# Performance work log

Hardware: AMD Instinct MI355X
Metric: run time of the kernel (lower is better)

Reference implementation:

```python
import math
import jax, jax.numpy as jnp
from jax import lax
import numpy as np

D_MODEL = 1024
BATCH = 8
SEQ = 2048
DEPTH = 1
DEC_BATCH = 128
DEC_SEQ = 1

D_MIX = D_MODEL
HG_WIDTH = D_MIX // 2
GDN_WIDTH = D_MIX - HG_WIDTH
HG_HEADS = 4
HG_KEY = 128
HG_VAL = HG_WIDTH // HG_HEADS
GDN_HEADS = 4
GDN_DK = 128
GDN_DV = GDN_WIDTH // GDN_HEADS
CONV_W = 4
CHUNK = 64
EPS = 1e-6

SPLITS = (HG_HEADS * HG_KEY, HG_HEADS * HG_KEY, HG_WIDTH, HG_WIDTH,
          GDN_HEADS * GDN_DK, GDN_HEADS * GDN_DK, GDN_WIDTH, GDN_WIDTH,
          GDN_HEADS, GDN_HEADS)
D_IN = sum(SPLITS)
SPLIT_POINTS = tuple(int(v) for v in np.cumsum(SPLITS)[:-1])
CONV_CH = 2 * GDN_HEADS * GDN_DK + GDN_WIDTH


def rmsnorm(x, w):
    x32 = x.astype(jnp.float32)
    y = x32 * lax.rsqrt(jnp.mean(x32 * x32, axis=-1, keepdims=True) + EPS)
    return (y * w.astype(jnp.float32)).astype(x.dtype)


def l2norm(x):
    return x * lax.rsqrt(jnp.sum(x * x, axis=-1, keepdims=True) + EPS)


def _chunks(a):
    B, T = a.shape[:2]
    a = a.reshape((B, T // CHUNK, CHUNK) + a.shape[2:])
    return jnp.moveaxis(jnp.moveaxis(a, 1, 0), 2, 3)


def _unchunks(o):
    n, B, H, C, V = o.shape
    return jnp.moveaxis(jnp.moveaxis(o, 0, 1), 3, 2).reshape(B, n * C, H, V)


def hgrn2_chunked(q, k, v, log_f, s0):
    causal = jnp.tril(jnp.ones((CHUNK, CHUNK), dtype=bool))

    def step(s, inp):
        qc, kc, vc, lfc = inp
        b = jnp.cumsum(lfc, axis=2)
        diff = b[:, :, :, None, :] - b[:, :, None, :, :]
        decay = jnp.exp(jnp.where(causal[:, :, None], diff, -jnp.inf))
        scores = jnp.einsum('bhtk,bhtsk,bhsk->bhts', qc, decay, kc)
        o = (jnp.einsum('bhts,bhsv->bhtv', scores, vc)
             + jnp.einsum('bhtk,bhkv->bhtv', qc * jnp.exp(b), s))
        b_last = b[:, :, -1:, :]
        s_new = (jnp.exp(b_last[:, :, 0, :])[..., None] * s
                 + jnp.einsum('bhsk,bhsv->bhkv', kc * jnp.exp(b_last - b), vc))
        return s_new, o

    s_fin, o = lax.scan(step, s0, (_chunks(q), _chunks(k), _chunks(v), _chunks(log_f)))
    return _unchunks(o), s_fin


def hgrn2_recurrent(q, k, v, log_f, s0):
    def step(s, inp):
        qt, kt, vt, lft = inp
        s = jnp.exp(lft)[..., None] * s + kt[..., None] * vt[:, :, None, :]
        return s, jnp.einsum('bhk,bhkv->bhv', qt, s)

    tm = lambda a: jnp.moveaxis(a, 1, 0)
    s_fin, o = lax.scan(step, s0, (tm(q), tm(k), tm(v), tm(log_f)))
    return jnp.moveaxis(o, 0, 1), s_fin


def gdn_chunked(q, k, v, beta, g, s0):
    causal = jnp.tril(jnp.ones((CHUNK, CHUNK), dtype=bool))
    strict = jnp.tril(jnp.ones((CHUNK, CHUNK), dtype=bool), k=-1)
    eye = jnp.eye(CHUNK, dtype=jnp.float32)
    V = v.shape[-1]

    def step(s, inp):
        qc, kc, vc, bc, gc = inp
        G = jnp.cumsum(gc, axis=-1)
        diff = G[..., :, None] - G[..., None, :]
        L = jnp.exp(jnp.where(causal, diff, -jnp.inf))
        kb = kc * bc[..., None]
        A = jnp.where(strict, jnp.einsum('bhtk,bhsk->bhts', kb, kc) * L, 0.0) + eye
        rhs = jnp.concatenate([vc * bc[..., None], kb * jnp.exp(G)[..., None]], axis=-1)
        sol = lax.linalg.triangular_solve(A, rhs, left_side=True, lower=True,
                                          unit_diagonal=True)
        u = sol[..., :V] - jnp.einsum('bhtk,bhkv->bhtv', sol[..., V:], s)
        attn = jnp.einsum('bhtk,bhsk->bhts', qc, kc) * L
        o = (jnp.einsum('bhtk,bhkv->bhtv', qc * jnp.exp(G)[..., None], s)
             + jnp.einsum('bhts,bhsv->bhtv', attn, u))
        G_last = G[..., -1:]
        s_new = (jnp.exp(G_last)[..., None] * s
                 + jnp.einsum('bhsk,bhsv->bhkv', kc * jnp.exp(G_last - G)[..., None], u))
        return s_new, o

    s_fin, o = lax.scan(step, s0, (_chunks(q), _chunks(k), _chunks(v),
                                   _chunks(beta), _chunks(g)))
    return _unchunks(o), s_fin


def gdn_recurrent(q, k, v, beta, g, s0):
    def step(s, inp):
        qt, kt, vt, bt, gt = inp
        s = jnp.exp(gt)[..., None, None] * s
        delta = (vt - jnp.einsum('bhk,bhkv->bhv', kt, s)) * bt[..., None]
        s = s + kt[..., None] * delta[:, :, None, :]
        return s, jnp.einsum('bhk,bhkv->bhv', qt, s)

    tm = lambda a: jnp.moveaxis(a, 1, 0)
    s_fin, o = lax.scan(step, s0, (tm(q), tm(k), tm(v), tm(beta), tm(g)))
    return jnp.moveaxis(o, 0, 1), s_fin


def hybrid_mixer(h, w_in, conv_w, lb, a_log, dt_bias, hg_norm, gdn_norm, w_out,
                 s_hg, s_gdn, conv_prev, chunked):
    f32 = jnp.float32
    B, T, _ = h.shape
    p = jnp.einsum('btd,de->bte', h, w_in).astype(f32)
    hq, hf, hi, hz, gq, gk, gv, gz, gb, ga = jnp.split(p, SPLIT_POINTS, axis=-1)

    fg = lb + (1.0 - lb) * jax.nn.sigmoid(hf)
    hg_q = hq.reshape(B, T, HG_HEADS, HG_KEY)
    hg_k = (1.0 - fg).reshape(B, T, HG_HEADS, HG_KEY)
    hg_lf = jnp.log(fg).reshape(B, T, HG_HEADS, HG_KEY)
    hg_v = hi.reshape(B, T, HG_HEADS, HG_VAL)

    qkv = jnp.concatenate([gq, gk, gv], axis=-1)
    padded = jnp.concatenate([conv_prev.astype(f32), qkv], axis=1)
    cw = conv_w.astype(f32)
    conv = sum(padded[:, j:j + T] * cw[j] for j in range(CONV_W))
    qkv_c = jax.nn.silu(conv)
    new_conv = padded[:, T:]
    cq, ck, cv = jnp.split(qkv_c, (GDN_HEADS * GDN_DK, 2 * GDN_HEADS * GDN_DK), axis=-1)
    gdn_q = l2norm(cq.reshape(B, T, GDN_HEADS, GDN_DK)) * (GDN_DK ** -0.5)
    gdn_k = l2norm(ck.reshape(B, T, GDN_HEADS, GDN_DK))
    gdn_v = cv.reshape(B, T, GDN_HEADS, GDN_DV)
    beta = jax.nn.sigmoid(gb)
    g = -jnp.exp(a_log.astype(f32)) * jax.nn.softplus(ga + dt_bias.astype(f32))

    s_hg = s_hg.astype(f32)
    s_gdn = s_gdn.astype(f32)
    if chunked:
        o_hg, s_hg_new = hgrn2_chunked(hg_q, hg_k, hg_v, hg_lf, s_hg)
        o_gdn, s_gdn_new = gdn_chunked(gdn_q, gdn_k, gdn_v, beta, g, s_gdn)
    else:
        o_hg, s_hg_new = hgrn2_recurrent(hg_q, hg_k, hg_v, hg_lf, s_hg)
        o_gdn, s_gdn_new = gdn_recurrent(gdn_q, gdn_k, gdn_v, beta, g, s_gdn)

    o_hg = rmsnorm(o_hg, hg_norm) * jax.nn.silu(hz.reshape(B, T, HG_HEADS, HG_VAL))
    o_gdn = rmsnorm(o_gdn, gdn_norm) * jax.nn.silu(gz.reshape(B, T, GDN_HEADS, GDN_DV))
    o = jnp.concatenate([o_hg.reshape(B, T, HG_WIDTH), o_gdn.reshape(B, T, GDN_WIDTH)], axis=-1)
    out = jnp.einsum('bte,ed->btd', o.astype(h.dtype), w_out)
    return out.astype(h.dtype), s_hg_new, s_gdn_new, new_conv


def setup_inputs(seed: int = 0) -> dict:
    key = jax.random.key(seed)
    ks = jax.random.split(key, 16)
    f32 = jnp.float32
    x_prompt = jax.random.normal(ks[0], (BATCH, SEQ, D_MODEL), f32)
    x_sample = jax.random.normal(ks[1], (DEC_BATCH, DEC_SEQ, D_MODEL), f32)
    state_hgrn = jax.random.normal(ks[2], (DEPTH, DEC_BATCH, HG_HEADS, HG_KEY, HG_VAL), f32) * 0.5
    state_gdn = jax.random.normal(ks[3], (DEPTH, DEC_BATCH, GDN_HEADS, GDN_DK, GDN_DV), f32) * (GDN_DK ** -0.5)
    state_gdn_conv = jax.random.normal(ks[4], (DEPTH, DEC_BATCH, CONV_W - 1, CONV_CH), f32)
    norm_w = 1.0 + 0.01 * jax.random.normal(ks[5], (DEPTH, D_MODEL), f32)
    w_in = jax.random.normal(ks[6], (DEPTH, D_MODEL, D_IN), f32) * (D_MODEL ** -0.5)
    hg_lb_logits = 0.1 * jax.random.normal(ks[7], (DEPTH + 1, HG_HEADS * HG_KEY), f32)
    conv_w = jax.random.normal(ks[8], (DEPTH, CONV_W, CONV_CH), f32) * (CONV_W ** -0.5)
    gdn_a_log = jnp.log(jax.random.uniform(ks[9], (DEPTH, GDN_HEADS), f32, 1.0, 16.0))
    dt = jnp.exp(jax.random.uniform(ks[10], (DEPTH, GDN_HEADS), f32, math.log(1e-3), math.log(1e-1)))
    gdn_dt_bias = dt + jnp.log(-jnp.expm1(-dt))
    hg_out_norm = 1.0 + 0.01 * jax.random.normal(ks[11], (DEPTH, HG_VAL), f32)
    gdn_out_norm = 1.0 + 0.01 * jax.random.normal(ks[12], (DEPTH, GDN_DV), f32)
    w_out = jax.random.normal(ks[13], (DEPTH, D_MIX, D_MODEL), f32) * (D_MIX ** -0.5)
    final_norm = 1.0 + 0.01 * jax.random.normal(ks[14], (D_MODEL,), f32)
    return {"x_prompt": x_prompt, "x_sample": x_sample,
            "state_hgrn": state_hgrn, "state_gdn": state_gdn, "state_gdn_conv": state_gdn_conv,
            "norm_w": norm_w, "w_in": w_in, "hg_lb_logits": hg_lb_logits, "conv_w": conv_w,
            "gdn_a_log": gdn_a_log, "gdn_dt_bias": gdn_dt_bias,
            "hg_out_norm": hg_out_norm, "gdn_out_norm": gdn_out_norm,
            "w_out": w_out, "final_norm": final_norm}


def reference(x_prompt, x_sample, state_hgrn, state_gdn, state_gdn_conv,
              norm_w, w_in, hg_lb_logits, conv_w, gdn_a_log, gdn_dt_bias,
              hg_out_norm, gdn_out_norm, w_out, final_norm):
    f32 = jnp.float32
    lower_bounds = jnp.cumsum(jax.nn.softmax(hg_lb_logits.astype(f32), axis=0), axis=0)
    hp, hs = x_prompt, x_sample
    p_hg, p_gdn, p_conv, s_hg_l, s_gdn_l, s_conv_l = [], [], [], [], [], []
    for l in range(DEPTH):
        lb = lower_bounds[l]
        z_hg = jnp.zeros((BATCH, HG_HEADS, HG_KEY, HG_VAL), f32)
        z_gdn = jnp.zeros((BATCH, GDN_HEADS, GDN_DK, GDN_DV), f32)
        z_conv = jnp.zeros((BATCH, CONV_W - 1, CONV_CH), f32)
        dp, a, b, c = hybrid_mixer(rmsnorm(hp, norm_w[l]), w_in[l], conv_w[l], lb,
                                   gdn_a_log[l], gdn_dt_bias[l], hg_out_norm[l],
                                   gdn_out_norm[l], w_out[l], z_hg, z_gdn, z_conv, True)
        hp = hp + dp
        p_hg.append(a.astype(x_prompt.dtype))
        p_gdn.append(b.astype(x_prompt.dtype))
        p_conv.append(c.astype(x_prompt.dtype))
        ds, a, b, c = hybrid_mixer(rmsnorm(hs, norm_w[l]), w_in[l], conv_w[l], lb,
                                   gdn_a_log[l], gdn_dt_bias[l], hg_out_norm[l],
                                   gdn_out_norm[l], w_out[l], state_hgrn[l], state_gdn[l],
                                   state_gdn_conv[l], False)
        hs = hs + ds
        s_hg_l.append(a.astype(state_hgrn.dtype))
        s_gdn_l.append(b.astype(state_gdn.dtype))
        s_conv_l.append(c.astype(state_gdn_conv.dtype))
    y_prompt = rmsnorm(hp, final_norm)
    y_sample = rmsnorm(hs, final_norm)
    new_hgrn_prompt = jnp.stack(p_hg, axis=0)
    new_gdn_prompt = jnp.stack(p_gdn, axis=0)
    new_conv_prompt = jnp.stack(p_conv, axis=0)
    new_hgrn_sample = jnp.stack(s_hg_l, axis=0)
    new_gdn_sample = jnp.stack(s_gdn_l, axis=0)
    new_conv_sample = jnp.stack(s_conv_l, axis=0)
    return (y_prompt, y_sample, new_hgrn_prompt, new_gdn_prompt, new_conv_prompt,
            new_hgrn_sample, new_gdn_sample, new_conv_sample)
```

## Files before the change

### kernel.hip

```cpp
#include <hip/hip_runtime.h>
#include <hip/hip_cooperative_groups.h>
#include <cstdio>
namespace cg = cooperative_groups;

#ifndef MEGA
#define MEGA 1
#define PROBE_GEMM 0
#define PROBE_SYNC 0
#define PROBE_G 0
#define DUP_MASK 0
#endif

typedef unsigned short u16;
using bf16x8 = __attribute__((ext_vector_type(8))) short;
using f32x4 = __attribute__((ext_vector_type(4))) float;
using u32x4 = __attribute__((ext_vector_type(4))) unsigned;
using u32x2 = __attribute__((ext_vector_type(2))) unsigned;

#define NTH 512
constexpr int MP = 16384, MS = 128, MT = 16512, DM = 1024, DIN = 4104, PQW = 2560;
constexpr float EPS = 1e-6f;
constexpr int LDK = 1088;
constexpr size_t LDS_BYTES = 139264;

// ... 293 lines not shown
#pragma unroll
          for (int n = 0; n < 4; ++n) {
            const int cc = cbase + n * 16 - 512;
            const f32x4 l0 = *(const f32x4*)(p.lb_logits + cc), l1 = *(const f32x4*)(p.lb_logits + 512 + cc);
#pragma unroll
            for (int e = 0; e < 4; ++e) lbv[n][e] = 1.f / (1.f + __expf(l1[e] - l0[e]));
          }
#pragma unroll
          for (int m = 0; m < 8; ++m)
#pragma unroll
            for (int n = 0; n < 4; ++n) {
              float v[4] = {acc[m][n][0], acc[m][n][1], acc[m][n][2], acc[m][n][3]};
              quad_transpose(v, lane2);
              f32x4 o;
#pragma unroll
              for (int e = 0; e < 4; ++e) o[e] = __logf(lbv[n][e] + (1.f - lbv[n][e]) * __builtin_amdgcn_rcpf(1.f + __expf(-v[e])));
              *(f32x4*)(LF + (size_t)(rbase + m * 16) * 512 + (cbase + n * 16 - 512)) = o;
            }
        } else {
          const bool gate = (sec == 3 || sec == 7);
          u16* dstb; int dstride, dcol;
          const int c0 = tn * 256 + (wid2 & 3) * 64;
          if (gate) { dstb = (u16*)(p.ws + W_GATES); dstride = 1024; dcol = sec == 3 ? c0 - 1536 : 512 + c0 - 3584; }
          else { dstb = (u16*)(p.ws + W_PQ); dstride = PQW; dcol = sec == 0 ? c0 : sec == 2 ? 512 + c0 - 1024 : 1024 + c0 - 2048; }
          char* ebuf = smem + STAGE_B + wid2 * 8192;
          const int wrow = (lane2 >> 4) * 4 + (lane2 & 3), wcol = (lane2 & 12);
          const int row00 = tm * 256 + (wid2 >> 2) * 128;
#pragma unroll
          for (int hf = 0; hf < 2; ++hf) {
#pragma unroll
            for (int m = 0; m < 4; ++m)
#pragma unroll
              for (int n = 0; n < 4; ++n) {
                float v[4] = {acc[hf * 4 + m][n][0], acc[hf * 4 + m][n][1], acc[hf * 4 + m][n][2], acc[hf * 4 + m][n][3]};
                if (gate) {
#pragma unroll
                  for (int e = 0; e < 4; ++e) v[e] = v[e] / (1.f + __expf(-v[e]));
                }
                quad_transpose(v, lane2);
                const int rl = m * 16 + wrow, cl = n * 16 + wcol;
                *(u32x2*)(ebuf + rl * 128 + ((cl * 2) ^ ((rl & 7) << 4))) = u32x2{pack2(v[0], v[1]), pack2(v[2], v[3])};
                if (sec >= 4 && sec <= 6) {
                  const int row = row00 + hf * 64 + rl, cc = c0 - 2048 + cl;
                  const int tt = row & 2047;
                  if (tt >= 2045) *(f32x4*)(p.out + O_CVP + (size_t)((row >> 11) * 3 + (tt - 2045)) * 1536 + cc) = f32x4{v[0], v[1], v[2], v[3]};
                }
              }
            asm volatile("s_waitcnt lgkmcnt(0)" ::: "memory");
#pragma unroll
            for (int i = 0; i < 8; ++i) {
              const int rl = i * 8 + (lane2 >> 3), ch = lane2 & 7;
              const u32x4 d = *(const u32x4*)(ebuf + rl * 128 + ((ch ^ (rl & 7)) << 4));
              *(u32x4*)(dstb + (size_t)(row00 + hf * 64 + rl) * dstride + dcol + ch * 8) = d;
            }
            asm volatile("s_waitcnt lgkmcnt(0)" ::: "memory");
          }
        }
      } else EPI_LOOP(0)
#undef EPI_LOOP
    }
  }
  const int nunits = MODE == 0 ? ntn * 16 : 0;
  int t3 = threadIdx.x;
  asm volatile("" : "+v"(t3));
  for (int u = bid; u < nunits; u += nb) {
    const int lane = t3 & 63, wid = t3 >> 6, fr = lane & 15, fq = lane >> 4;
    const u16* ar = A + (size_t)(MP + wid * 16 + fr) * LDK + fq * 8;
    const u16* br = Bt + (size_t)(u * 16 + fr) * LDK + fq * 8;
    f32x4 acc0 = {0.f, 0.f, 0.f, 0.f}, acc1 = {0.f, 0.f, 0.f, 0.f};
#pragma unroll 4
    for (int ks = 0; ks < 32; ks += 2) {
      const bf16x8 a0 = *(const bf16x8*)(ar + ks * 32), b0 = *(const bf16x8*)(br + ks * 32);
      const bf16x8 a1 = *(const bf16x8*)(ar + ks * 32 + 32), b1 = *(const bf16x8*)(br + ks * 32 + 32);
      acc0 = mfma16(a0, b0, acc0);
      acc1 = mfma16(a1, b1, acc1);
    }
    float v[4] = {acc0[0] + acc1[0], acc0[1] + acc1[1], acc0[2] + acc1[2], acc0[3] + acc1[3]};
    quad_transpose(v, lane);
    epi_store4<EPI, -1>(p, MP + wid * 16 + fq * 4 + (lane & 3), u * 16 + (fr & ~3), v);
  }
  __syncthreads();
}

#define RAW_BARRIER() do { asm volatile("s_waitcnt lgkmcnt(0)" ::: "memory"); __builtin_amdgcn_s_barrier(); asm volatile("" ::: "memory"); } while (0)
__device__ void hgrn_item(const Params& p, char* smem, int idx) {
  const int tid = opaque_tid(), lane = tid & 63, w = tid >> 6;
  const int lr = lane & 15, lq = lane >> 4;
  const int h = idx & 3, c = (idx >> 2) & 31, b = idx >> 7;
  const int r0 = b * 2048 + c * 64;
  const u16* PQ = (const u16*)(p.ws + W_PQ);
  const float* LF = (const float*)(p.ws + W_LF);
  u16* QS = (u16*)(p.ws + W_QS);
  u16* O0 = (u16*)(p.ws + W_H);
  u16* NB = (u16*)(p.out);
  float* DVEC = (float*)(p.ws + W_DVEC);
  u16* qt = (u16*)smem;
  u16* kt = qt + 64 * 136;
  u16* ktT = kt + 64 * 136;
  u16* vT = ktT + 128 * 72;
  u16* sc = vT + 128 * 72;
  float* ps = (float*)(sc + 64 * 72);
  const int col = tid & 127, part = tid >> 7;
  float lfv[16], bcum[16];
  {
    const float* lfp = LF + (size_t)(r0 + part * 16) * 512 + h * 128 + col;
#pragma unroll
    for (int i = 0; i < 16; ++i) lfv[i] = lfp[(size_t)i * 512];
    float run = 0.f;
#pragma unroll
    for (int i = 0; i < 16; ++i) { run += lfv[i]; bcum[i] = run; }
    ps[part * 128 + col] = run;
  }
  u16 qraw[16], vraw[16];
  {
    const u16* qp0 = PQ + (size_t)(r0 + part * 16) * PQW + h * 128 + col;
#pragma unroll
    for (int i = 0; i < 16; ++i) { qraw[i] = qp0[(size_t)i * PQW]; vraw[i] = qp0[(size_t)i * PQW + 512]; }
  }
  RAW_BARRIER();
  {
    float off = 0.f, blast = 0.f;
#pragma unroll
    for (int pp = 0; pp < 4; ++pp) { float t = ps[pp * 128 + col]; blast += t; if (pp < part) off += t; }
    u16* qsout = QS + ((size_t)idx * 64 + part * 16) * 128 + col;
#pragma unroll
    for (int i = 0; i < 16; ++i) {
      const float bb = bcum[i] + off;
      const int row = part * 16 + i;
      const float q = bf2f(qraw[i]);
      const u16 v = vraw[i];
      qsout[i * 128] = f2bf(q * __expf(bb));
      qt[row * 136 + col] = f2bf(q * __expf(bb - blast));
      const float kk = (1.f - __expf(lfv[i])) * __expf(blast - bb);
      const u16 kbv = f2bf(kk);
      kt[row * 136 + col] = kbv;
      ktT[col * 72 + row] = kbv;
      vT[col * 72 + row] = v;
    }
    if (part == 0) DVEC[idx * 128 + col] = __expf(blast);
  }
  RAW_BARRIER();
  {
    const int tr = w >> 1;
    bf16x8 a[4];
#pragma unroll
    for (int ks = 0; ks < 4; ++ks) a[ks] = frag(qt, tr * 16, 136, ks * 32, lane);
#pragma unroll
    for (int tci = 0; tci < 2; ++tci) {
      const int tc = (w & 1) * 2 + tci;
      f32x4 acc = {0.f, 0.f, 0.f, 0.f};
#pragma unroll
      for (int ks = 0; ks < 4; ++ks) acc = mfma16(a[ks], frag(kt, tc * 16, 136, ks * 32, lane), acc);
#pragma unroll
      for (int j = 0; j < 4; ++j) {
        const int t = tr * 16 + lq * 4 + j, s = tc * 16 + lr;
        sc[t * 72 + s] = f2bf(t >= s ? acc[j] : 0.f);
      }
    }
  }
  RAW_BARRIER();
  {
    const int tr = w >> 1;
    const bf16x8 a0 = frag(sc, tr * 16, 72, 0, lane), a1 = frag(sc, tr * 16, 72, 32, lane);
#pragma unroll
    for (int tci = 0; tci < 4; ++tci) {
      const int tc = (w & 1) * 4 + tci;
      f32x4 acc = {0.f, 0.f, 0.f, 0.f};
      acc = mfma16(a0, frag(vT, tc * 16, 72, 0, lane), acc);
      acc = mfma16(a1, frag(vT, tc * 16, 72, 32, lane), acc);
      {
        float v[4] = {acc[0], acc[1], acc[2], acc[3]};
        quad_transpose(v, lane);
        store4_bf16(O0 + ((size_t)idx * 64 + tr * 16 + lq * 4 + (lane & 3)) * 128 + tc * 16 + (lr & 12), v);
      }
    }
  }
  {
    const int tr = w;
    const bf16x8 a0 = frag(ktT, tr * 16, 72, 0, lane), a1 = frag(ktT, tr * 16, 72, 32, lane);
#pragma unroll
    for (int tc = 0; tc < 8; ++tc) {
      f32x4 acc = {0.f, 0.f, 0.f, 0.f};
      acc = mfma16(a0, frag(vT, tc * 16, 72, 0, lane), acc);
      acc = mfma16(a1, frag(vT, tc * 16, 72, 32, lane), acc);
      {
        float v[4] = {acc[0], acc[1], acc[2], acc[3]};
        quad_transpose(v, lane);
        store4_bf16(NB + ((size_t)idx * 128 + tr * 16 + lq * 4 + (lane & 3)) * 128 + tc * 16 + (lr & 12), v);
      }
    }
  }
  RAW_BARRIER();
}

template <int J>
struct SolveCol {
  static __device__ __forceinline__ void run(f32x4 (&x)[16], const f32x4 (&a)[16], const float* AT) {
    if constexpr (J < 63) {
      f32x4 an[16];
      if constexpr (J + 1 < 63) {
#pragma unroll
        for (int B = (J + 2) / 4; B < 16; ++B) an[B] = *(const f32x4*)(AT + (J + 1) * 64 + B * 4);
      }
      __builtin_amdgcn_sched_barrier(0);
      const float xj = x[J / 4][J % 4];
#pragma unroll
      for (int B = (J + 1) / 4; B < 16; ++B) x[B] -= a[B] * xj;
      __builtin_amdgcn_sched_barrier(0);
      SolveCol<J + 1>::run(x, an, AT);
    }
  }
};

__device__ void gdn_item(const Params& p, char* smem, int idx) {
  const int tid = opaque_tid(), lane = tid & 63, w = tid >> 6;
  const int lr = lane & 15, lq = lane >> 4;
  const int h = idx & 3, c = (idx >> 2) & 31, b = idx >> 7;
  const int r0 = b * 2048 + c * 64;
  const u16* PQ = (const u16*)(p.ws + W_PQ);
  const float* BETA = (const float*)(p.ws + W_BETA);
  const float* GDEC = (const float*)(p.ws + W_GDEC);
  u16* QS = (u16*)(p.ws + W_QS);
  u16* O0 = (u16*)(p.ws + W_H);
  u16* NB = (u16*)(p.out);
  u16* MNEG = (u16*)(p.ws + W_MNEG);
  float* DSC = (float*)(p.ws + W_DSC);
  u16* kb = (u16*)smem;
  u16* qb = kb + 64 * 136;
  u16* vS = qb + 64 * 136;
  float* Asol = (float*)(vS + 64 * 128);
  u16* attn = (u16*)(Asol + 64 * 64);
  u16* khT = attn + 64 * 72;
  u16* WT = khT + 128 * 72;
  u16* U0T = WT + 128 * 72;
  float* gc = (float*)(U0T + 128 * 72);
  float* bet = gc + 64;

  if (w == 0) {
    float g = GDEC[(size_t)(r0 + lane) * 4 + h];
#pragma unroll
    for (int o = 1; o < 64; o <<= 1) { float t = __shfl_up(g, o, 64); if (lane >= o) g += t; }
    gc[lane] = g;
    bet[lane] = BETA[(size_t)(r0 + lane) * 4 + h];
  }
  for (int rep_ = 0; rep_ < ((PROBE_G & 1) ? 2 : 1); ++rep_)
  {
    const int chq = 1024 + h * 128 + 2 * lane;
    const int cwq = h * 128 + 2 * lane;
    float cw[3][4][2];
#pragma unroll
    for (int ty = 0; ty < 3; ++ty)
#pragma unroll
      for (int j = 0; j < 4; ++j) {
        float2 t2 = *(const float2*)(p.conv_w + j * 1536 + ty * 512 + cwq);
        cw[ty][j][0] = t2.x; cw[ty][j][1] = t2.y;
      }
    float win[3][3][2];
    const int t0 = w * 8;
#pragma unroll
    for (int a = 0; a < 3; ++a) {
      const int rr = t0 - 3 + a;
      const bool valid = (c > 0) || (rr >= 0);
#pragma unroll
      for (int ty = 0; ty < 3; ++ty) {
        unsigned u = 0;
        if (valid) u = *(const unsigned*)(PQ + (ptrdiff_t)(r0 + rr) * PQW + chq + ty * 512);
        win[ty][a][0] = bf2f((u16)(u & 0xffff)); win[ty][a][1] = bf2f((u16)(u >> 16));
      }
    }
#pragma unroll
    for (int tt = 0; tt < 8; ++tt) {
      const int t = t0 + tt;
      float cv[3][2];
#pragma unroll
      for (int ty = 0; ty < 3; ++ty) {
        unsigned u = *(const unsigned*)(PQ + (size_t)(r0 + t) * PQW + chq + ty * 512);
        float c0 = bf2f((u16)(u & 0xffff)), c1 = bf2f((u16)(u >> 16));
        float s0 = cw[ty][0][0] * win[ty][0][0] + cw[ty][1][0] * win[ty][1][0] + cw[ty][2][0] * win[ty][2][0] + cw[ty][3][0] * c0;
        float s1 = cw[ty][0][1] * win[ty][0][1] + cw[ty][1][1] * win[ty][1][1] + cw[ty][2][1] * win[ty][2][1] + cw[ty][3][1] * c1;
        win[ty][0][0] = win[ty][1][0]; win[ty][0][1] = win[ty][1][1];
        win[ty][1][0] = win[ty][2][0]; win[ty][1][1] = win[ty][2][1];
        win[ty][2][0] = c0; win[ty][2][1] = c1;
        cv[ty][0] = siluf_(s0); cv[ty][1] = siluf_(s1);
      }
      float ssq = wave_sum(cv[0][0] * cv[0][0] + cv[0][1] * cv[0][1]);
      float ssk = wave_sum(cv[1][0] * cv[1][0] + cv[1][1] * cv[1][1]);
      const float rq = rsqrtf(ssq + EPS) * 0.08838834764831845f;
      const float rk = rsqrtf(ssk + EPS);
      *(unsigned*)(qb + t * 136 + 2 * lane) = pack2(cv[0][0] * rq, cv[0][1] * rq);
      *(unsigned*)(kb + t * 136 + 2 * lane) = pack2(cv[1][0] * rk, cv[1][1] * rk);
      *(unsigned*)(vS + t * 128 + 2 * lane) = pack2(cv[2][0], cv[2][1]);
    }
  }
  RAW_BARRIER();
  {
    const int which = w >> 2, tr = w & 3;
    const u16* Asrc = which ? qb : kb;
    bf16x8 a[4];
#pragma unroll
    for (int ks = 0; ks < 4; ++ks) a[ks] = frag(Asrc, tr * 16, 136, ks * 32, lane);
#pragma unroll
    for (int tc = 0; tc < 4; ++tc) {
      f32x4 acc = {0.f, 0.f, 0.f, 0.f};
#pragma unroll
      for (int ks = 0; ks < 4; ++ks) acc = mfma16(a[ks], frag(kb, tc * 16, 136, ks * 32, lane), acc);
#pragma unroll
      for (int j = 0; j < 4; ++j) {
        const int t = tr * 16 + lq * 4 + j, s = tc * 16 + lr;
        const float L = __expf(fminf(gc[t] - gc[s], 0.f));
        if (which == 0) Asol[s * 64 + t] = (t > s) ? bet[t] * acc[j] * L : 0.f;
        else attn[t * 72 + s] = f2bf((t >= s) ? acc[j] * L : 0.f);
      }
    }
  }
  RAW_BARRIER();
  for (int rep_ = 0; rep_ < ((PROBE_G & 2) ? 2 : 1); ++rep_) {
  if (tid < 256) {
    f32x4 x[16];
    if (tid < 128) {
#pragma unroll
      for (int s = 0; s < 64; ++s) { x[s >> 2][s & 3] = bf2f(vS[s * 128 + tid]) * bet[s]; if ((s & 7) == 7) __builtin_amdgcn_sched_barrier(0); }
    } else {
#pragma unroll
      for (int s = 0; s < 64; ++s) { x[s >> 2][s & 3] = bf2f(kb[s * 136 + tid - 128]) * bet[s] * __expf(gc[s]); if ((s & 7) == 7) __builtin_amdgcn_sched_barrier(0); }
    }
    {
      f32x4 a0[16];
#pragma unroll
      for (int B = 0; B < 16; ++B) a0[B] = *(const f32x4*)(Asol + B * 4);
      SolveCol<0>::run(x, a0, Asol);
    }
    u16* dst = (tid < 128) ? (U0T + tid * 72) : (WT + (tid - 128) * 72);
#pragma unroll
    for (int s8 = 0; s8 < 8; ++s8) {
      *(u32x4*)(dst + s8 * 8) = u32x4{pack2(x[2 * s8][0], x[2 * s8][1]), pack2(x[2 * s8][2], x[2 * s8][3]),
                                      pack2(x[2 * s8 + 1][0], x[2 * s8 + 1][1]), pack2(x[2 * s8 + 1][2], x[2 * s8 + 1][3])};
    }
  } else {
    const float glast = gc[63];
    const int e0 = tid - 256;
#pragma unroll 4
    for (int i = 0; i < 32; ++i) {
      const int e = e0 + 256 * i;
      const int s = e & 63, kd = e >> 6;
      khT[kd * 72 + s] = f2bf(bf2f(kb[s * 136 + kd]) * __expf(glast - gc[s]));
    }
  }
  RAW_BARRIER();
  }
  for (int rep_ = 0; rep_ < ((PROBE_G & 4) ? 2 : 1); ++rep_) {
  {
    const int tr = w & 3, half = w >> 2;
    const u16* Bsrc = half ? U0T : WT;
    const bf16x8 a0 = frag(attn, tr * 16, 72, 0, lane), a1 = frag(attn, tr * 16, 72, 32, lane);
#pragma unroll 2
    for (int tc = 0; tc < 8; ++tc) {
      f32x4 acc = {0.f, 0.f, 0.f, 0.f};
      acc = mfma16(a0, frag(Bsrc, tc * 16, 72, 0, lane), acc);
      acc = mfma16(a1, frag(Bsrc, tc * 16, 72, 32, lane), acc);
      {
        float v[4];
#pragma unroll
        for (int j = 0; j < 4; ++j) {
          const int t = tr * 16 + lq * 4 + j, n = tc * 16 + lr;
          v[j] = half == 0 ? bf2f(qb[t * 136 + n]) * __expf(gc[t]) - acc[j] : acc[j];
        }
        quad_transpose(v, lane);
        const size_t o = ((size_t)(1024 + idx) * 64 + tr * 16 + lq * 4 + (lane & 3)) * 128 + tc * 16 + (lr & 12);
        store4_bf16((half == 0 ? QS : O0) + o, v);
      }
    }
  }
  {
    const int tr = w;
    const bf16x8 a0 = frag(khT, tr * 16, 72, 0, lane), a1 = frag(khT, tr * 16, 72, 32, lane);
#pragma unroll 2
    for (int tc = 0; tc < 16; ++tc) {
      const u16* Bsrc = tc < 8 ? WT : U0T;
      const int tcc = tc & 7;
      f32x4 acc = {0.f, 0.f, 0.f, 0.f};
      acc = mfma16(a0, frag(Bsrc, tcc * 16, 72, 0, lane), acc);
      acc = mfma16(a1, frag(Bsrc, tcc * 16, 72, 32, lane), acc);
      {
        float v[4];
#pragma unroll
        for (int j = 0; j < 4; ++j) v[j] = tc < 8 ? -acc[j] : acc[j];
        quad_transpose(v, lane);
        const size_t o = (size_t)(tr * 16 + lq * 4 + (lane & 3)) * 128 + tcc * 16 + (lr & 12);
        store4_bf16((tc < 8 ? MNEG + (size_t)idx * 16384 : NB + (size_t)(1024 + idx) * 16384) + o, v);
      }
    }
  }
  }
// ... 254 lines not shown
  __syncthreads();
  {
    const int j = 2 + (tid >> 8), which = (tid >> 7) & 1, c = tid & 127;
    const float r = which == 0 ? rsqrtf(sc[j * 4 + 0] + EPS) * 0.08838834764831845f : rsqrtf(sc[j * 4 + 1] + EPS);
    vec[(j * 4 + which) * 128 + c] *= r;
  }
  __syncthreads();
  if (w < 2) {
    const int j = 2 + w;
    const float qk = wave_sum(vec[(j * 4 + 0) * 128 + lane] * vec[(j * 4 + 1) * 128 + lane] +
                              vec[(j * 4 + 0) * 128 + 64 + lane] * vec[(j * 4 + 1) * 128 + 64 + lane]);
    if (lane == 0) sc[j * 4 + 2] = qk;
  }
  __syncthreads();
  const int n = tid & 127, kp = tid >> 7;
  float cur[32], nxt[32];
  {
    const int it = bid, b = (it >> 2) & 127, h = it & 3;
    const float* S = p.state_hgrn + ((size_t)(b * 4 + h) * 128) * 128;
#pragma unroll
    for (int i = 0; i < 32; ++i) cur[i] = S[(kp * 32 + i) * 128 + n];
  }
#pragma unroll
  for (int j = 0; j < 4; ++j) {
    const int it = bid + 256 * j, b = (it >> 2) & 127, h = it & 3, row = MP + b;
    if (j < 3) {
      const int it2 = bid + 256 * (j + 1), b2 = (it2 >> 2) & 127, h2 = it2 & 3;
      const float* S2 = ((j + 1) < 2 ? p.state_hgrn : p.state_gdn) + ((size_t)(b2 * 4 + h2) * 128) * 128;
#pragma unroll
      for (int i = 0; i < 32; ++i) nxt[i] = S2[(kp * 32 + i) * 128 + n];
    }
    const float* fq = vec + (j * 4 + 0) * 128;
    const float* fk = vec + (j * 4 + 1) * 128;
    const float* fv = vec + (j * 4 + 2) * 128;
    const float* fe = vec + (j * 4 + 3) * 128;
    if (j < 2) {
      float* So = p.out + O_HGS + ((size_t)(b * 4 + h) * 128) * 128;
      const float vn = fv[n];
      float o = 0.f;
#pragma unroll
      for (int i = 0; i < 32; ++i) {
        const int k = kp * 32 + i;
        const float sn = fe[k] * cur[i] + fk[k] * vn;
        So[k * 128 + n] = sn;
        o += fq[k] * sn;
      }
      red[kp * 128 + n] = o;
      __syncthreads();
      if (tid < 128) OPRE[(size_t)row * 1024 + h * 128 + tid] = red[tid] + red[128 + tid] + red[256 + tid] + red[384 + tid];
      __syncthreads();
    } else {
      float* So = p.out + O_GDS + ((size_t)(b * 4 + h) * 128) * 128;
      const float eg = __expf(GDEC[(size_t)row * 4 + h]);
      const float beta = BETA[(size_t)row * 4 + h];
      float ks_ = 0.f, qs_ = 0.f;
#pragma unroll
      for (int i = 0; i < 32; ++i) {
        const int k = kp * 32 + i;
        cur[i] *= eg;
        ks_ += fk[k] * cur[i];
        qs_ += fq[k] * cur[i];
      }
      red[kp * 128 + n] = ks_;
      red[512 + kp * 128 + n] = qs_;
      __syncthreads();
      const float kS = red[n] + red[128 + n] + red[256 + n] + red[384 + n];
      const float delta = (fv[n] - kS) * beta;
#pragma unroll
      for (int i = 0; i < 32; ++i) {
        const int k = kp * 32 + i;
        So[k * 128 + n] = cur[i] + fk[k] * delta;
      }
      if (tid < 128) {
        const float qS = red[512 + n] + red[640 + n] + red[768 + n] + red[896 + n];
        OPRE[(size_t)row * 1024 + 512 + h * 128 + n] = qS + sc[j * 4 + 2] * delta;
      }
      __syncthreads();
    }
#pragma unroll
    for (int i = 0; i < 32; ++i) cur[i] = nxt[i];
  }
}

__device__ void phase3(const Params& p, char* smem, int bid, int nb) {
  for (int u = bid; u < 256; u += nb) {
    int uu = u;
    if (nb == 256) {
      const int xcd = u & 7, j = u >> 3;
      uu = ((xcd * 8 + (j >> 2)) << 2) | (j & 3);
    }
    if (uu < 128) scan_unit<0>(p, smem, uu); else scan_unit<1>(p, smem, uu - 128);
    if (DUP_MASK & 256) { if (uu < 128) scan_unit<0>(p, smem, uu); else scan_unit<1>(p, smem, uu - 128); }
  }
  if (nb == 256) {
    if ((bid & 7) < 4) {
      const int rank = (bid >> 3) * 4 + (bid & 3);
      sample_block4(p, smem, rank);
      sample_block4(p, smem, rank + 128);
    }
  } else {
    for (int it = bid; it < 1024; it += nb) sample_item(p, smem, it);
  }
}

__device__ void phase4(const Params& p, int bid, int nb) {
  const int tid = opaque_tid(), lane = tid & 63, w = tid >> 6;
  const float* OPRE = (const float*)(p.ws + W_PQ);
  const u16* GATES = (const u16*)(p.ws + W_GATES);
  u16* A2 = (u16*)(p.ws + W_QS);
  constexpr int NG = MT / 8;
  for (int g = bid; g < NG; g += 2 * nb) {
    const bool two = (g + nb) < NG;
    const int rows[2] = {g * 8 + w, (two ? g + nb : g) * 8 + w};
    f32x4 v[2][4];
    u32x2 gt[2][4];
#pragma unroll
    for (int r = 0; r < 2; ++r)
#pragma unroll
      for (int i = 0; i < 4; ++i) {
        const int col = i * 256 + lane * 4;
        v[r][i] = *(const f32x4*)(OPRE + (size_t)rows[r] * 1024 + col);
        gt[r][i] = *(const u32x2*)(GATES + (size_t)rows[r] * 1024 + col);
      }
#pragma unroll
    for (int r = 0; r < 2; ++r) {
      if (r == 1 && !two) break;
#pragma unroll
      for (int i = 0; i < 4; ++i) {
        const int col = i * 256 + lane * 4;
        float ss = v[r][i][0] * v[r][i][0] + v[r][i][1] * v[r][i][1] + v[r][i][2] * v[r][i][2] + v[r][i][3] * v[r][i][3];
        ss += dpp_mov<0xB1, 0xf>(ss);
        ss += dpp_mov<0x4E, 0xf>(ss);
        ss += dpp_mov<0x141, 0xf>(ss);
        ss += dpp_mov<0x140, 0xf>(ss);
        ss += __shfl_xor(ss, 16, 64);
        const float rstd = rsqrtf(ss * (1.f / 128.f) + EPS);
        const f32x4 nw = *(const f32x4*)((col < 512 ? p.hg_norm : p.gdn_norm) + (col & 127));
        float gg[4];
        unpack4(gt[r][i], gg);
        *(u32x2*)(A2 + (size_t)rows[r] * LDK + col) =
            u32x2{pack2(v[r][i][0] * rstd * nw[0] * gg[0], v[r][i][1] * rstd * nw[1] * gg[1]),
                  pack2(v[r][i][2] * rstd * nw[2] * gg[2], v[r][i][3] * rstd * nw[3] * gg[3])};
      }
    }
  }
}

__device__ void phase6(const Params& p, int bid, int nb) {
  const int tid = opaque_tid(), lane = tid & 63, w = tid >> 6;
  constexpr int NG = MT / 8, NR = 4;
  for (int g = bid; g < NG; g += NR * nb) {
    float* y[NR];
    bool ok[NR];
    float4 xv[NR][4];
    float ss[NR];
#pragma unroll
    for (int r = 0; r < NR; ++r) {
      ok[r] = (g + r * nb) < NG;
      const int row = (ok[r] ? g + r * nb : g) * 8 + w;
      y[r] = row < MP ? p.out + O_YP + (size_t)row * 1024 : p.out + O_YS + (size_t)(row - MP) * 1024;
#pragma unroll
      for (int i = 0; i < 4; ++i) xv[r][i] = *(const float4*)(y[r] + i * 256 + lane * 4);
    }
#pragma unroll
    for (int r = 0; r < NR; ++r) {
      ss[r] = 0.f;
#pragma unroll
      for (int i = 0; i < 4; ++i) ss[r] += xv[r][i].x * xv[r][i].x + xv[r][i].y * xv[r][i].y + xv[r][i].z * xv[r][i].z + xv[r][i].w * xv[r][i].w;
      ss[r] = wave_sum(ss[r]);
    }
#pragma unroll
    for (int r = 0; r < NR; ++r) {
      if (ok[r]) {
        const float rstd = rsqrtf(ss[r] * (1.f / 1024.f) + EPS);
#pragma unroll
        for (int i = 0; i < 4; ++i) {
          const float4 nw = *(const float4*)(p.final_norm + i * 256 + lane * 4);
          float4 o;
          o.x = xv[r][i].x * rstd * nw.x; o.y = xv[r][i].y * rstd * nw.y; o.z = xv[r][i].z * rstd * nw.z; o.w = xv[r][i].w * rstd * nw.w;
          *(float4*)(y[r] + i * 256 + lane * 4) = o;
        }
      }
    }
  }
}


#define XB_TMO      128
#define XB_XCNT(j)  (256  + 64 * (j))
#define XB_XSUB(j)  (1280 + 64 * (j))
#define XB_XGEN(j)  (2304 + 64 * (j))
#define XB_TOP      3328
#define XB_TOPGEN   3392
#define XCD_BAR_WORDS 3456
#define XB_SPIN_CAP (1u << 18)
#define LAS __attribute__((address_space(3)))
__device__ __forceinline__ unsigned xb_ld(unsigned* p)              { return __hip_atomic_load(p, __ATOMIC_RELAXED, __HIP_MEMORY_SCOPE_AGENT); }
__device__ __forceinline__ unsigned xb_add(unsigned* p, unsigned v) { return __hip_atomic_fetch_add(p, v, __ATOMIC_RELAXED, __HIP_MEMORY_SCOPE_AGENT); }
__device__ __forceinline__ unsigned xb_xcc_id() { return (unsigned)__builtin_amdgcn_s_getreg((3 << 11) | 20) & 0xFu; }
#define XB_SPIN(cond, bar) do { unsigned _sp = 0; while (cond) { __builtin_amdgcn_s_sleep(1); \
    if ((++_sp & 255u) == 0u) { if (xb_ld(&(bar)[XB_TMO])) break; if (_sp > XB_SPIN_CAP) { atomicAdd(&(bar)[XB_TMO], 1u); break; } } } } while (0)
struct XcdBarrier { unsigned* bar; unsigned x; volatile LAS unsigned* st; };
__device__ __forceinline__ XcdBarrier xcd_barrier_post(unsigned* bar, volatile LAS unsigned* st) {
  XcdBarrier b; b.bar = bar; b.x = xb_xcc_id(); b.st = st;
  if (threadIdx.x == 0) (void)xb_add(&bar[XB_XCNT(b.x)], 1u);
  return b;
}
__device__ __forceinline__ void xcd_barrier_complete(unsigned* bar, unsigned x, unsigned& nloc, unsigned& nx) {
  const unsigned G = gridDim.x * gridDim.y * gridDim.z;
  unsigned sum, cnt, mine, sp = 0u;
  for (;;) {
    sum = 0u; cnt = 0u; mine = 0u;
#pragma unroll
    for (unsigned j = 0; j < 16; ++j) { const unsigned c = xb_ld(&bar[XB_XCNT(j)]); sum += c; cnt += (c > 0u) ? 1u : 0u; mine = (j == x) ? c : mine; }
    if (sum == G) break;
    __builtin_amdgcn_s_sleep(1);
    if ((++sp & 255u) == 0u) { if (xb_ld(&bar[XB_TMO])) break; if (sp > XB_SPIN_CAP) { atomicAdd(&bar[XB_TMO], 1u); break; } }
  }
  nloc = mine > 0u ? mine : 1u; nx = cnt > 0u ? cnt : 1u;
}
__device__ __forceinline__ void xcd_barrier(const XcdBarrier& b) {
  asm volatile("s_waitcnt vmcnt(0)" ::: "memory");
  __syncthreads();
  if (threadIdx.x == 0) {
    unsigned* bar = b.bar;
    __builtin_amdgcn_s_waitcnt(0);
    unsigned nloc = b.st[0], nx = b.st[1];
    if (nloc == 0u) { xcd_barrier_complete(bar, b.x, nloc, nx); b.st[0] = nloc; b.st[1] = nx; }
    const unsigned old = xb_add(&bar[XB_XSUB(b.x)], 1u);
    const unsigned gen = old / nloc;
    if (old + 1u == (gen + 1u) * nloc) {
      __builtin_amdgcn_fence(__ATOMIC_RELEASE, "agent");
      asm volatile("s_waitcnt vmcnt(0)" ::: "memory");
      const unsigned og = xb_add(&bar[XB_TOP], 1u);
      const unsigned tg = og / nx;
      if (og + 1u == (tg + 1u) * nx) xb_add(&bar[XB_TOPGEN], 1u);
      else XB_SPIN(xb_ld(&bar[XB_TOPGEN]) == tg, bar);
      __builtin_amdgcn_fence(__ATOMIC_ACQUIRE, "agent");
      xb_add(&bar[XB_XGEN(b.x)], 1u);
      asm volatile("s_waitcnt vmcnt(0)" ::: "memory");
    } else {
      XB_SPIN(xb_ld(&bar[XB_XGEN(b.x)]) == gen, bar);
      __builtin_amdgcn_fence(__ATOMIC_ACQUIRE, "agent");
      asm volatile("s_waitcnt vmcnt(0)" ::: "memory");
    }
  }
  __syncthreads();
}

template <int PH>
__device__ __forceinline__ void run_phase(const Params& p, char* smem, int bid, int nb) {
  if (PH == 0) phase0(p, smem, bid, nb);
  else if (PH == 1) gemm_phase<0>(p, (const u16*)(p.ws + W_H), (const u16*)(p.ws + W_WINT), 16, smem, bid, nb);
  else if (PH == 2) phase2(p, smem, bid, nb);
  else if (PH == 3) phase3(p, smem, bid, nb);
  else if (PH == 4) phase4(p, bid, nb);
  else if (PH == 5) gemm_phase<1>(p, (const u16*)(p.ws + W_QS), (const u16*)(p.ws + W_WOUTT), 4, smem, bid, nb);
  else phase6(p, bid, nb);
}

#if MEGA
__global__ void __launch_bounds__(NTH) mega_kernel(Params p) {
  extern __shared__ __attribute__((aligned(16))) char smem[];
  cg::grid_group grid = cg::this_grid();
  const int bid = blockIdx.x, nb = gridDim.x;
  if (p.out == nullptr) grid.sync();
  volatile LAS unsigned* st = (volatile LAS unsigned*)(unsigned)(size_t)(smem + LDS_BYTES - 16);
  if (threadIdx.x == 0) { st[0] = 0u; st[1] = 0u; }
  __syncthreads();
  const XcdBarrier xb = xcd_barrier_post((unsigned*)(p.ws + W_BAR), st);
#define GSYNC() xcd_barrier(xb)
#define RUNP(k) run_phase<k>(p, smem, bid, nb); GSYNC(); if (DUP_MASK & (1 << k)) { run_phase<k>(p, smem, bid, nb); GSYNC(); }
  RUNP(0)
  if (PROBE_SYNC) { for (int i_ = 0; i_ < PROBE_SYNC; ++i_) GSYNC(); }
  RUNP(1)
  if (PROBE_GEMM) { gemm_phase<0, PROBE_GEMM>(p, (const u16*)(p.ws + W_H), (const u16*)(p.ws + W_WINT), 16, smem, bid, nb); GSYNC(); }
  RUNP(2) RUNP(3) RUNP(4) RUNP(5)
#undef RUNP
#undef GSYNC
  run_phase<6>(p, smem, bid, nb);
}
#else
template <int PH>
__global__ void __launch_bounds__(NTH) phase_kernel(Params p) {
  extern __shared__ __attribute__((aligned(16))) char smem[];
  run_phase<PH>(p, smem, blockIdx.x, gridDim.x);
}
template <int PH>
static void launch_phase(const Params& p, int grid, hipStream_t stream) {
  hipFuncSetAttribute((const void*)phase_kernel<PH>, hipFuncAttributeMaxDynamicSharedMemorySize, (int)LDS_BYTES);
  hipLaunchKernelGGL(phase_kernel<PH>, dim3(grid), dim3(NTH), LDS_BYTES, stream, p);
}
#endif

extern "C" void kernel_launch(void* const* d_in, const int* in_sizes, int n_in, void* d_out, int out_size,
                              void* d_ws, size_t ws_size, hipStream_t stream) {
  Params p{};
  p.x_prompt = (const float*)d_in[0];
  p.x_sample = (const float*)d_in[1];
  p.state_hgrn = (const float*)d_in[2];
  p.state_gdn = (const float*)d_in[3];
  p.state_conv = (const float*)d_in[4];
  p.norm_w = (const float*)d_in[5];
  p.w_in = (const float*)d_in[6];
  p.lb_logits = (const float*)d_in[7];
  p.conv_w = (const float*)d_in[8];
  p.a_log = (const float*)d_in[9];
  p.dt_bias = (const float*)d_in[10];
  p.hg_norm = (const float*)d_in[11];
  p.gdn_norm = (const float*)d_in[12];
  p.w_out = (const float*)d_in[13];
  p.final_norm = (const float*)d_in[14];
  p.out = (float*)d_out;
  p.ws = (char*)d_ws;
  if (ws_size < W_END) { fprintf(stderr, "workspace too small: %zu < %zu\n", ws_size, (size_t)W_END); return; }
#if MEGA
  static int grid_blocks = 0;
  if (!grid_blocks) {
    int dev = 0, cus = 0, per_cu = 0;
    hipGetDevice(&dev);
    hipDeviceGetAttribute(&cus, hipDeviceAttributeMultiprocessorCount, dev);
    hipFuncSetAttribute((const void*)mega_kernel, hipFuncAttributeMaxDynamicSharedMemorySize, (int)LDS_BYTES);
    hipOccupancyMaxActiveBlocksPerMultiprocessor(&per_cu, mega_kernel, NTH, LDS_BYTES);
    if (per_cu < 1) per_cu = 1;
    grid_blocks = cus * per_cu;
  }
  (void)hipMemsetAsync((char*)d_ws + W_BAR, 0, XCD_BAR_WORDS * sizeof(unsigned), stream);
  void* args[] = {&p};
  hipError_t e = hipLaunchCooperativeKernel((void*)mega_kernel, dim3(grid_blocks), dim3(NTH), args, LDS_BYTES, stream);
  if (e != hipSuccess) fprintf(stderr, "cooperative launch failed: %s (grid %d)\n", hipGetErrorString(e), grid_blocks);
#else
  const int grid = 256;
  launch_phase<0>(p, grid, stream);
  launch_phase<1>(p, grid, stream);
  launch_phase<2>(p, grid, stream);
  launch_phase<3>(p, grid, stream);
  launch_phase<4>(p, grid, stream);
  launch_phase<5>(p, grid, stream);
  launch_phase<6>(p, grid, stream);
#endif
}
```

Baseline: 651.4 us.

## Vectorize HGRN transposed LDS stores, pad solve matrix stride, ticket-assign scan units per XCD

```diff
diff --git a/kernel.hip b/kernel.hip
--- a/kernel.hip
+++ b/kernel.hip
@@ -399,6 +399,68 @@
   __syncthreads();
 }
 
+#define XB_TMO      128
+#define XB_XCNT(j)  (256  + 64 * (j))
+#define XB_XSUB(j)  (1280 + 64 * (j))
+#define XB_XGEN(j)  (2304 + 64 * (j))
+#define XB_TOP      3328
+#define XB_TOPGEN   3392
+#define XCD_BAR_WORDS 3456
+#define XB_SPIN_CAP (1u << 18)
+#define LAS __attribute__((address_space(3)))
+__device__ __forceinline__ unsigned xb_ld(unsigned* p)              { return __hip_atomic_load(p, __ATOMIC_RELAXED, __HIP_MEMORY_SCOPE_AGENT); }
+__device__ __forceinline__ unsigned xb_add(unsigned* p, unsigned v) { return __hip_atomic_fetch_add(p, v, __ATOMIC_RELAXED, __HIP_MEMORY_SCOPE_AGENT); }
+__device__ __forceinline__ unsigned xb_xcc_id() { return (unsigned)__builtin_amdgcn_s_getreg((3 << 11) | 20) & 0xFu; }
+#define XB_SPIN(cond, bar) do { unsigned _sp = 0; while (cond) { __builtin_amdgcn_s_sleep(1); \
+    if ((++_sp & 255u) == 0u) { if (xb_ld(&(bar)[XB_TMO])) break; if (_sp > XB_SPIN_CAP) { atomicAdd(&(bar)[XB_TMO], 1u); break; } } } } while (0)
+struct XcdBarrier { unsigned* bar; unsigned x; volatile LAS unsigned* st; };
+__device__ __forceinline__ XcdBarrier xcd_barrier_post(unsigned* bar, volatile LAS unsigned* st) {
+  XcdBarrier b; b.bar = bar; b.x = xb_xcc_id(); b.st = st;
+  if (threadIdx.x == 0) (void)xb_add(&bar[XB_XCNT(b.x)], 1u);
+  return b;
+}
+__device__ __forceinline__ void xcd_barrier_complete(unsigned* bar, unsigned x, unsigned& nloc, unsigned& nx) {
+  const unsigned G = gridDim.x * gridDim.y * gridDim.z;
+  unsigned sum, cnt, mine, sp = 0u;
+  for (;;) {
+    sum = 0u; cnt = 0u; mine = 0u;
+#pragma unroll
+    for (unsigned j = 0; j < 16; ++j) { const unsigned c = xb_ld(&bar[XB_XCNT(j)]); sum += c; cnt += (c > 0u) ? 1u : 0u; mine = (j == x) ? c : mine; }
+    if (sum == G) break;
+    __builtin_amdgcn_s_sleep(1);
+    if ((++sp & 255u) == 0u) { if (xb_ld(&bar[XB_TMO])) break; if (sp > XB_SPIN_CAP) { atomicAdd(&bar[XB_TMO], 1u); break; } }
+  }
+  nloc = mine > 0u ? mine : 1u; nx = cnt > 0u ? cnt : 1u;
+}
+__device__ __forceinline__ void xcd_barrier(const XcdBarrier& b) {
+  asm volatile("s_waitcnt vmcnt(0)" ::: "memory");
+  __syncthreads();
+  if (threadIdx.x == 0) {
+    unsigned* bar = b.bar;
+    __builtin_amdgcn_s_waitcnt(0);
+    unsigned nloc = b.st[0], nx = b.st[1];
+    if (nloc == 0u) { xcd_barrier_complete(bar, b.x, nloc, nx); b.st[0] = nloc; b.st[1] = nx; }
+    const unsigned old = xb_add(&bar[XB_XSUB(b.x)], 1u);
+    const unsigned gen = old / nloc;
+    if (old + 1u == (gen + 1u) * nloc) {
+      __builtin_amdgcn_fence(__ATOMIC_RELEASE, "agent");
+      asm volatile("s_waitcnt vmcnt(0)" ::: "memory");
+      const unsigned og = xb_add(&bar[XB_TOP], 1u);
+      const unsigned tg = og / nx;
+      if (og + 1u == (tg + 1u) * nx) xb_add(&bar[XB_TOPGEN], 1u);
+      else XB_SPIN(xb_ld(&bar[XB_TOPGEN]) == tg, bar);
+      __builtin_amdgcn_fence(__ATOMIC_ACQUIRE, "agent");
+      xb_add(&bar[XB_XGEN(b.x)], 1u);
+      asm volatile("s_waitcnt vmcnt(0)" ::: "memory");
+    } else {
+      XB_SPIN(xb_ld(&bar[XB_XGEN(b.x)]) == gen, bar);
+      __builtin_amdgcn_fence(__ATOMIC_ACQUIRE, "agent");
+      asm volatile("s_waitcnt vmcnt(0)" ::: "memory");
+    }
+  }
+  __syncthreads();
+}
+
 #define RAW_BARRIER() do { asm volatile("s_waitcnt lgkmcnt(0)" ::: "memory"); __builtin_amdgcn_s_barrier(); asm volatile("" ::: "memory"); } while (0)
 __device__ void hgrn_item(const Params& p, char* smem, int idx) {
   const int tid = opaque_tid(), lane = tid & 63, w = tid >> 6;
@@ -440,19 +502,25 @@
 #pragma unroll
     for (int pp = 0; pp < 4; ++pp) { float t = ps[pp * 128 + col]; blast += t; if (pp < part) off += t; }
     u16* qsout = QS + ((size_t)idx * 64 + part * 16) * 128 + col;
+    float kkv[16];
 #pragma unroll
     for (int i = 0; i < 16; ++i) {
       const float bb = bcum[i] + off;
       const int row = part * 16 + i;
       const float q = bf2f(qraw[i]);
-      const u16 v = vraw[i];
       qsout[i * 128] = f2bf(q * __expf(bb));
       qt[row * 136 + col] = f2bf(q * __expf(bb - blast));
-      const float kk = (1.f - __expf(lfv[i])) * __expf(blast - bb);
-      const u16 kbv = f2bf(kk);
-      kt[row * 136 + col] = kbv;
-      ktT[col * 72 + row] = kbv;
-      vT[col * 72 + row] = v;
+      kkv[i] = (1.f - __expf(lfv[i])) * __expf(blast - bb);
+      kt[row * 136 + col] = f2bf(kkv[i]);
+    }
+#pragma unroll
+    for (int hh = 0; hh < 2; ++hh) {
+      *(u32x4*)(ktT + col * 72 + part * 16 + hh * 8) =
+          u32x4{pack2(kkv[hh * 8 + 0], kkv[hh * 8 + 1]), pack2(kkv[hh * 8 + 2], kkv[hh * 8 + 3]),
+                pack2(kkv[hh * 8 + 4], kkv[hh * 8 + 5]), pack2(kkv[hh * 8 + 6], kkv[hh * 8 + 7])};
+      *(u32x4*)(vT + col * 72 + part * 16 + hh * 8) =
+          u32x4{(unsigned)vraw[hh * 8 + 0] | ((unsigned)vraw[hh * 8 + 1] << 16), (unsigned)vraw[hh * 8 + 2] | ((unsigned)vraw[hh * 8 + 3] << 16),
+                (unsigned)vraw[hh * 8 + 4] | ((unsigned)vraw[hh * 8 + 5] << 16), (unsigned)vraw[hh * 8 + 6] | ((unsigned)vraw[hh * 8 + 7] << 16)};
     }
     if (part == 0) DVEC[idx * 128 + col] = __expf(blast);
   }
@@ -510,6 +578,7 @@
   RAW_BARRIER();
 }
 
+constexpr int ASTR = 68;
 template <int J>
 struct SolveCol {
   static __device__ __forceinline__ void run(f32x4 (&x)[16], const f32x4 (&a)[16], const float* AT) {
@@ -517,7 +586,7 @@
       f32x4 an[16];
       if constexpr (J + 1 < 63) {
 #pragma unroll
-        for (int B = (J + 2) / 4; B < 16; ++B) an[B] = *(const f32x4*)(AT + (J + 1) * 64 + B * 4);
+        for (int B = (J + 2) / 4; B < 16; ++B) an[B] = *(const f32x4*)(AT + (J + 1) * ASTR + B * 4);
       }
       __builtin_amdgcn_sched_barrier(0);
       const float xj = x[J / 4][J % 4];
@@ -546,7 +615,7 @@
   u16* qb = kb + 64 * 136;
   u16* vS = qb + 64 * 136;
   float* Asol = (float*)(vS + 64 * 128);
-  u16* attn = (u16*)(Asol + 64 * 64);
+  u16* attn = (u16*)(Asol + 64 * ASTR);
   u16* khT = attn + 64 * 72;
   u16* WT = khT + 128 * 72;
   u16* U0T = WT + 128 * 72;
@@ -625,7 +694,7 @@
       for (int j = 0; j < 4; ++j) {
         const int t = tr * 16 + lq * 4 + j, s = tc * 16 + lr;
         const float L = __expf(fminf(gc[t] - gc[s], 0.f));
-        if (which == 0) Asol[s * 64 + t] = (t > s) ? bet[t] * acc[j] * L : 0.f;
+        if (which == 0) Asol[s * ASTR + t] = (t > s) ? bet[t] * acc[j] * L : 0.f;
         else attn[t * 72 + s] = f2bf((t >= s) ? acc[j] * L : 0.f);
       }
     }
@@ -1046,7 +1115,39 @@
   }
 }
 
+#define XB_TICKET(j) (3456 + 16 * (j))
 __device__ void phase3(const Params& p, char* smem, int bid, int nb) {
+  volatile LAS unsigned* st = (volatile LAS unsigned*)(unsigned)(size_t)(smem + LDS_BYTES - 16);
+  unsigned* bar = (unsigned*)(p.ws + W_BAR);
+  if (threadIdx.x == 0) {
+    unsigned ok = (nb == 256) ? 1u : 0u, rank = 0u;
+    const unsigned x = xb_xcc_id();
+    unsigned npop = 0u;
+    for (unsigned j = 0; j < 16; ++j) {
+      const unsigned c = xb_ld(&bar[XB_XCNT(j)]);
+      if (c != 0u) { ++npop; if (c != 32u) ok = 0u; if (j < x) ++rank; }
+    }
+    if (npop != 8u) ok = 0u;
+    unsigned ticket = 0u;
+    if (ok) ticket = xb_add(&bar[XB_TICKET(x)], 1u);
+    st[2] = ok ? (0x100u | (rank << 5) | (ticket & 31u)) : 0u;
+  }
+  __syncthreads();
+  const unsigned place = st[2];
+  __syncthreads();
+  if (place) {
+    const int r = (place >> 5) & 7, t = place & 31;
+    const int g = (t >> 2) * 8 + r;
+    const int uu = (g << 2) | (t & 3);
+    if (uu < 128) scan_unit<0>(p, smem, uu); else scan_unit<1>(p, smem, uu - 128);
+    if (DUP_MASK & 256) { if (uu < 128) scan_unit<0>(p, smem, uu); else scan_unit<1>(p, smem, uu - 128); }
+    if (uu < 128) {
+      const int rankH = r * 16 + t;
+      sample_block4(p, smem, rankH);
+      sample_block4(p, smem, rankH + 128);
+    }
+    return;
+  }
   for (int u = bid; u < 256; u += nb) {
     int uu = u;
     if (nb == 256) {
@@ -1054,7 +1155,6 @@
       uu = ((xcd * 8 + (j >> 2)) << 2) | (j & 3);
     }
     if (uu < 128) scan_unit<0>(p, smem, uu); else scan_unit<1>(p, smem, uu - 128);
-    if (DUP_MASK & 256) { if (uu < 128) scan_unit<0>(p, smem, uu); else scan_unit<1>(p, smem, uu - 128); }
   }
   if (nb == 256) {
     if ((bid & 7) < 4) {
@@ -1149,68 +1249,6 @@
   }
 }
 
-
-#define XB_TMO      128
-#define XB_XCNT(j)  (256  + 64 * (j))
-#define XB_XSUB(j)  (1280 + 64 * (j))
-#define XB_XGEN(j)  (2304 + 64 * (j))
-#define XB_TOP      3328
-#define XB_TOPGEN   3392
-#define XCD_BAR_WORDS 3456
-#define XB_SPIN_CAP (1u << 18)
-#define LAS __attribute__((address_space(3)))
-__device__ __forceinline__ unsigned xb_ld(unsigned* p)              { return __hip_atomic_load(p, __ATOMIC_RELAXED, __HIP_MEMORY_SCOPE_AGENT); }
-__device__ __forceinline__ unsigned xb_add(unsigned* p, unsigned v) { return __hip_atomic_fetch_add(p, v, __ATOMIC_RELAXED, __HIP_MEMORY_SCOPE_AGENT); }
-__device__ __forceinline__ unsigned xb_xcc_id() { return (unsigned)__builtin_amdgcn_s_getreg((3 << 11) | 20) & 0xFu; }
-#define XB_SPIN(cond, bar) do { unsigned _sp = 0; while (cond) { __builtin_amdgcn_s_sleep(1); \
-    if ((++_sp & 255u) == 0u) { if (xb_ld(&(bar)[XB_TMO])) break; if (_sp > XB_SPIN_CAP) { atomicAdd(&(bar)[XB_TMO], 1u); break; } } } } while (0)
-struct XcdBarrier { unsigned* bar; unsigned x; volatile LAS unsigned* st; };
-__device__ __forceinline__ XcdBarrier xcd_barrier_post(unsigned* bar, volatile LAS unsigned* st) {
-  XcdBarrier b; b.bar = bar; b.x = xb_xcc_id(); b.st = st;
-  if (threadIdx.x == 0) (void)xb_add(&bar[XB_XCNT(b.x)], 1u);
-  return b;
-}
-__device__ __forceinline__ void xcd_barrier_complete(unsigned* bar, unsigned x, unsigned& nloc, unsigned& nx) {
-  const unsigned G = gridDim.x * gridDim.y * gridDim.z;
-  unsigned sum, cnt, mine, sp = 0u;
-  for (;;) {
-    sum = 0u; cnt = 0u; mine = 0u;
-#pragma unroll
-    for (unsigned j = 0; j < 16; ++j) { const unsigned c = xb_ld(&bar[XB_XCNT(j)]); sum += c; cnt += (c > 0u) ? 1u : 0u; mine = (j == x) ? c : mine; }
-    if (sum == G) break;
-    __builtin_amdgcn_s_sleep(1);
-    if ((++sp & 255u) == 0u) { if (xb_ld(&bar[XB_TMO])) break; if (sp > XB_SPIN_CAP) { atomicAdd(&bar[XB_TMO], 1u); break; } }
-  }
-  nloc = mine > 0u ? mine : 1u; nx = cnt > 0u ? cnt : 1u;
-}
-__device__ __forceinline__ void xcd_barrier(const XcdBarrier& b) {
-  asm volatile("s_waitcnt vmcnt(0)" ::: "memory");
-  __syncthreads();
-  if (threadIdx.x == 0) {
-    unsigned* bar = b.bar;
-    __builtin_amdgcn_s_waitcnt(0);
-    unsigned nloc = b.st[0], nx = b.st[1];
-    if (nloc == 0u) { xcd_barrier_complete(bar, b.x, nloc, nx); b.st[0] = nloc; b.st[1] = nx; }
-    const unsigned old = xb_add(&bar[XB_XSUB(b.x)], 1u);
-    const unsigned gen = old / nloc;
-    if (old + 1u == (gen + 1u) * nloc) {
-      __builtin_amdgcn_fence(__ATOMIC_RELEASE, "agent");
-      asm volatile("s_waitcnt vmcnt(0)" ::: "memory");
-      const unsigned og = xb_add(&bar[XB_TOP], 1u);
-      const unsigned tg = og / nx;
-      if (og + 1u == (tg + 1u) * nx) xb_add(&bar[XB_TOPGEN], 1u);
-      else XB_SPIN(xb_ld(&bar[XB_TOPGEN]) == tg, bar);
-      __builtin_amdgcn_fence(__ATOMIC_ACQUIRE, "agent");
-      xb_add(&bar[XB_XGEN(b.x)], 1u);
-      asm volatile("s_waitcnt vmcnt(0)" ::: "memory");
-    } else {
-      XB_SPIN(xb_ld(&bar[XB_XGEN(b.x)]) == gen, bar);
-      __builtin_amdgcn_fence(__ATOMIC_ACQUIRE, "agent");
-      asm volatile("s_waitcnt vmcnt(0)" ::: "memory");
-    }
-  }
-  __syncthreads();
-}
 
 template <int PH>
 __device__ __forceinline__ void run_phase(const Params& p, char* smem, int bid, int nb) {
@@ -1289,7 +1327,7 @@
     if (per_cu < 1) per_cu = 1;
     grid_blocks = cus * per_cu;
   }
-  (void)hipMemsetAsync((char*)d_ws + W_BAR, 0, XCD_BAR_WORDS * sizeof(unsigned), stream);
+  (void)hipMemsetAsync((char*)d_ws + W_BAR, 0, 16384, stream);
   void* args[] = {&p};
   hipError_t e = hipLaunchCooperativeKernel((void*)mega_kernel, dim3(grid_blocks), dim3(NTH), args, LDS_BYTES, stream);
   if (e != hipSuccess) fprintf(stderr, "cooperative launch failed: %s (grid %d)\n", hipGetErrorString(e), grid_blocks);
```

New measurement: 646.6 us. No clear change (-0.7%).
